# Kernel tuning notes

Hardware: AMD Instinct MI355X
Metric: run time of the kernel (lower is better)

The kernel has to match this reference:

```python
"""Hybrid decoder trunk: DEPTH layers, each a single sandwich-normalised, adaLN-conditioned
mixer sub-layer with two parallel causal token mixers (RWKV-7 time mixing and a short
gated width-3 convolution) merged by per-channel sigmoid gates (Griffin-style).

Inputs:
  x  (BATCH, SEQ, D_MODEL) residual stream
  c  (BATCH, D_MODEL)      per-sequence conditioning vector
  per-layer parameters stacked on a leading DEPTH axis.
Output:
  (BATCH, SEQ, D_MODEL) residual stream after DEPTH layers.
"""
import jax, jax.numpy as jnp
from jax import lax

D_MODEL = 2048
BATCH = 4
SEQ = 4096
DEPTH = 4

D_A = D_MODEL // 2
HEAD_SIZE = 64
N_HEADS_A = D_A // HEAD_SIZE
LORA_W = 64
LORA_A = 64
D_B = D_MODEL // 2
CONV_WIDTH = 3
N_BRANCH = 2
RMS_EPS = 1e-6
GN_EPS = 64e-5

COLS_A = 3 * D_A + LORA_W + LORA_A
OFF_ZA = COLS_A
OFF_B = OFF_ZA + D_A
OFF_GATE = OFF_B + 4 * D_B
N_IN = OFF_GATE + N_BRANCH * D_MODEL


def rms_norm(x, g):
    xf = x.astype(jnp.float32)
    y = xf * lax.rsqrt(jnp.mean(xf * xf, axis=-1, keepdims=True) + RMS_EPS)
    return (y * g.astype(jnp.float32)).astype(x.dtype)


def shift_time(u, n):
    return jnp.pad(u, ((0, 0), (n, 0), (0, 0)))[:, : u.shape[1]]


def wkv7_scan(r, decay, k, v, kk, b):
    def step(S, inp):
        r_t, w_t, k_t, v_t, kk_t, b_t = inp
        sa = jnp.einsum('bhvk,bhk->bhv', S, -kk_t)
        S = (S * w_t[:, :, None, :]
             + sa[..., None] * b_t[:, :, None, :]
             + v_t[..., None] * k_t[:, :, None, :])
        y_t = jnp.einsum('bhvk,bhk->bhv', S, r_t)
        return S, y_t
    xs = (jnp.swapaxes(r, 0, 1), jnp.swapaxes(decay, 0, 1), jnp.swapaxes(k, 0, 1),
          jnp.swapaxes(v, 0, 1), jnp.swapaxes(kk, 0, 1), jnp.swapaxes(b, 0, 1))
    bsz, _, nh, n = r.shape
    S0 = jnp.zeros((bsz, nh, n, n), jnp.float32)
    _, y = lax.scan(step, S0, xs)
    return jnp.swapaxes(y, 0, 1)


def rwkv7_mix(pa, w0, w2, a0, a2, k_k, k_a, r_k, lnx_g, lnx_b):
    bsz, t, _ = pa.shape
    pa = pa.astype(jnp.float32)
    r = pa[..., :D_A]
    k = pa[..., D_A:2 * D_A]
    v = pa[..., 2 * D_A:3 * D_A]
    xw = pa[..., 3 * D_A:3 * D_A + LORA_W]
    xa = pa[..., 3 * D_A + LORA_W:]
    f = lambda p: p.astype(jnp.float32)
    w_log = -jax.nn.softplus(-(f(w0) + jnp.tanh(xw) @ f(w2))) - 0.5
    decay = jnp.exp(-jnp.exp(w_log))
    a = jax.nn.sigmoid(f(a0) + xa @ f(a2))
    hs = (bsz, t, N_HEADS_A, HEAD_SIZE)
    kk = (k * f(k_k)).reshape(hs)
    kk = kk / jnp.maximum(jnp.sqrt(jnp.sum(kk * kk, axis=-1, keepdims=True)), 1e-12)
    k = k * (1.0 + (a - 1.0) * f(k_a))
    r_h, k_h, v_h = r.reshape(hs), k.reshape(hs), v.reshape(hs)
    b_h = kk * a.reshape(hs)
    y = wkv7_scan(r_h, decay.reshape(hs), k_h, v_h, kk, b_h)
    mu = jnp.mean(y, axis=-1, keepdims=True)
    var = jnp.mean(jnp.square(y - mu), axis=-1, keepdims=True)
    y = ((y - mu) * lax.rsqrt(var + GN_EPS)).reshape(bsz, t, D_A) * f(lnx_g) + f(lnx_b)
    bonus = jnp.sum(r_h * k_h * f(r_k), axis=-1, keepdims=True) * v_h
    return y + bonus.reshape(bsz, t, D_A)


def short_conv_mix(pb, conv_w):
    bg = pb[..., :D_B]
    cg = pb[..., D_B:2 * D_B]
    hb = pb[..., 2 * D_B:]
    u = cg * hb
    y = conv_w[0] * shift_time(u, 2) + conv_w[1] * shift_time(u, 1) + conv_w[2] * u
    return bg * y


def setup_inputs(seed: int = 0) -> dict:
    key = jax.random.key(seed)
    ks = jax.random.split(key, 24)
    L, D = DEPTH, D_MODEL
    nrm = lambda k, s, sc: jax.random.normal(k, s, jnp.float32) * sc
    return {
        "x": nrm(ks[0], (BATCH, SEQ, D), 1.0),
        "c": nrm(ks[1], (BATCH, D), 1.0),
        "ada_w": nrm(ks[2], (L, D, 3 * D), 0.5 * D ** -0.5),
        "ada_b": nrm(ks[3], (L, 3 * D), 0.01),
        "pre_gain": 1.0 + nrm(ks[4], (L, D), 0.05),
        "post_gain": 1.0 + nrm(ks[5], (L, D), 0.05),
        "w_in": nrm(ks[6], (L, D, N_IN), D ** -0.5),
        "mu_shift": jax.random.uniform(ks[7], (L, COLS_A), jnp.float32),
        "w0": nrm(ks[8], (L, D_A), 1.0),
        "w2": nrm(ks[9], (L, LORA_W, D_A), 0.5 * LORA_W ** -0.5),
        "a0": nrm(ks[10], (L, D_A), 0.5),
        "a2": nrm(ks[11], (L, LORA_A, D_A), 0.5 * LORA_A ** -0.5),
        "k_k": 0.85 + nrm(ks[12], (L, D_A), 0.05),
        "k_a": 1.0 + nrm(ks[13], (L, D_A), 0.05),
        "r_k": nrm(ks[14], (L, N_HEADS_A, HEAD_SIZE), 0.1),
        "lnx_gain": 1.0 + nrm(ks[15], (L, D_A), 0.05),
        "lnx_bias": nrm(ks[16], (L, D_A), 0.01),
        "conv_w": nrm(ks[17], (L, CONV_WIDTH, D_B), CONV_WIDTH ** -0.5),
        "p_a": nrm(ks[18], (L, D_A, D), D_A ** -0.5),
        "p_b": nrm(ks[19], (L, D_B, D), D_B ** -0.5),
        "w_out": nrm(ks[20], (L, D, D), D ** -0.5),
    }


def reference(x, c, ada_w, ada_b, pre_gain, post_gain, w_in, mu_shift, w0, w2, a0, a2,
              k_k, k_a, r_k, lnx_gain, lnx_bias, conv_w, p_a, p_b, w_out):
    D = D_MODEL
    c_act = jax.nn.silu(c)
    for l in range(DEPTH):
        mod = c_act @ ada_w[l] + ada_b[l]
        shift = mod[:, None, :D]
        scale = mod[:, None, D:2 * D]
        gate = mod[:, None, 2 * D:]
        h = rms_norm(x, pre_gain[l]) * (1.0 + scale) + shift
        proj = h @ w_in[l]
        pa = proj[..., :COLS_A]
        pa = pa + (shift_time(pa, 1) - pa) * mu_shift[l]
        z_a = proj[..., OFF_ZA:OFF_B]
        pb = proj[..., OFF_B:OFF_B + 3 * D_B]
        z_b = proj[..., OFF_B + 3 * D_B:OFF_GATE]
        g_a = proj[..., OFF_GATE:OFF_GATE + D]
        g_b = proj[..., OFF_GATE + D:]
        y_a = rwkv7_mix(pa, w0[l], w2[l], a0[l], a2[l], k_k[l], k_a[l], r_k[l],
                        lnx_gain[l], lnx_bias[l]).astype(x.dtype)
        y_a = (y_a * jax.nn.silu(z_a)) @ p_a[l]
        y_b = (short_conv_mix(pb, conv_w[l]) * jax.nn.silu(z_b)) @ p_b[l]
        m = jax.nn.sigmoid(g_a) * y_a + jax.nn.sigmoid(g_b) * y_b
        o = m @ w_out[l]
        x = x + gate * rms_norm(o, post_gain[l])
    return x
```

## Files before the change

### kernel.hip

```cpp
#define MK_MULTI 0
#include <hip/hip_runtime.h>
#include <hip/hip_cooperative_groups.h>
#include <cstdio>
#include <cstdint>
namespace cg = cooperative_groups;
namespace pg8 {
#define PG8_LAS __attribute__((address_space(3)))
typedef unsigned short bf16_t;
typedef short bf16x8 __attribute__((ext_vector_type(8)));
typedef float f32x4 __attribute__((ext_vector_type(4)));
typedef unsigned u32x4 __attribute__((ext_vector_type(4)));
constexpr int BM = 256, BK = 64, HALF = 128, HTB = HALF * BK * 2  , STAGE_BYTES = 8 * HTB, NXCD = 8, WGM = 8;

__host__ __device__ __forceinline__ int lds_byte(int r, int c) { const int st = (r >> 4) * 2 + (c >> 5), rr = r & 15, cc = c & 31, ob = rr * 64 + cc * 2; return st * 1024 + (ob ^ (((ob >> 9) & 1) << 5)); }
__host__ __device__ __forceinline__ void stage_rc(int b, int& R, int& C) { const int st = b / 1024, sb = b % 1024, swz = sb ^ (((sb >> 9) & 1) << 5); R = (st >> 1) * 16 + swz / 64; C = (st & 1) * 32 + (swz % 64) / 2; }
__host__ __device__ __forceinline__ int perm32(int rho) { const int n = rho >> 4, i = rho & 15; return 8 * (i >> 2) + 4 * n + (i & 3); }

struct Unit { int pm, pn; };
struct Gemm { const bf16_t* A; const bf16_t* Bt; int M, N, K; };

struct StaticOrder {
    int nM, nN, nwg, G, c;
    __host__ __device__ void init(int M, int N, int G_, int c_) { nM = M / BM; nN = N / BM; nwg = nM * nN; G = G_; c = c_; }
    __host__ __device__ bool next(int i, Unit& u) const {
        const long L = (long)i * G + c; if (L >= nwg) return false;
        int wgid = (int)L; { const int q = nwg / NXCD, r = nwg % NXCD, xcd = wgid % NXCD, off = wgid / NXCD; wgid = (xcd < r ? xcd * (q + 1) : r * (q + 1) + (xcd - r) * q) + off; }
        const int nig = WGM * nN, gid = wgid / nig, fm = gid * WGM, gsz = (nM - fm) < WGM ? (nM - fm) : WGM;
        u.pm = fm + ((wgid % nig) % gsz); u.pn = (wgid % nig) / gsz; return true;
    }
    __device__ __forceinline__ void a_ready(const Unit&) const {}
    __device__ __forceinline__ void done(const Unit&) const {}
};
__device__ __forceinline__ unsigned cvt_pk_bf16(float lo, float hi) { unsigned r; asm volatile("v_cvt_pk_bf16_f32 %0, %1, %2" : "=v"(r) : "v"(lo), "v"(hi)); return r; }
typedef float f32x2 __attribute__((ext_vector_type(2)));

__device__ __forceinline__ float fsig(float x) { return __builtin_amdgcn_rcpf(1.0f + __expf(-x)); }
__device__ __forceinline__ float bflo(unsigned w) { return __uint_as_float(w << 16); }
__device__ __forceinline__ float bfhi(unsigned w) { return __uint_as_float(w & 0xffff0000u); }
constexpr int LDP = 12544;
constexpr int PC_GA = 8448, PC_GB = 10496;

struct EpiProj {
    static constexpr bool PERM = true, AFTER_DRAIN = false, MID = false;
    bf16_t* O;
    __device__ __forceinline__ void operator()(const f32x4 (&acc)[2][2][4][2], const Unit& u, int wr, int wc, int fr, int fq) const {
        const int pn = u.pn;
        const int act = (pn >= 33) ? 2 : (((pn >= 13 && pn < 17) || (pn >= 29 && pn < 33)) ? 1 : 0);
        const int row0 = u.pm * BM + wr * 64 + fr, col0 = pn * BM + wc * 32 + 8 * fq;
#pragma unroll
        for (int ai = 0; ai < 2; ++ai)
#pragma unroll
            for (int m = 0; m < 4; ++m) { bf16_t* rowp = O + (size_t)(row0 + ai * HALF + m * 16) * LDP + col0;
#pragma unroll
                for (int bj = 0; bj < 2; ++bj) { f32x4 v0 = acc[ai][bj][m][0], v1 = acc[ai][bj][m][1];
                    if (act == 1) {
#pragma unroll
                        for (int j = 0; j < 4; ++j) { v0[j] = v0[j] * fsig(v0[j]); v1[j] = v1[j] * fsig(v1[j]); } }
                    else if (act == 2) {
#pragma unroll
                        for (int j = 0; j < 4; ++j) { v0[j] = fsig(v0[j]); v1[j] = fsig(v1[j]); } }
                    u32x4 w; w.x = cvt_pk_bf16(v0[0], v0[1]); w.y = cvt_pk_bf16(v0[2], v0[3]); w.z = cvt_pk_bf16(v1[0], v1[1]); w.w = cvt_pk_bf16(v1[2], v1[3]);
                    *(u32x4*)(rowp + bj * HALF) = w; } }
    }
};
struct EpiGateAB {
    static constexpr bool PERM = true, AFTER_DRAIN = false, MID = true;
    const bf16_t* P; bf16_t* O;
    __device__ __forceinline__ void mid(f32x4 (&acc)[2][2][4][2], const Unit& u, int wr, int wc, int fr, int fq) const {
        int row0 = u.pm * BM + wr * 64 + fr, col0 = u.pn * BM + wc * 32 + 8 * fq;
        asm volatile("" : "+v"(row0), "+v"(col0));
#pragma unroll
        for (int ai = 0; ai < 2; ++ai)
#pragma unroll
            for (int m = 0; m < 4; ++m) { const size_t row = (size_t)(row0 + ai * HALF + m * 16);
#pragma unroll
                for (int bj = 0; bj < 2; ++bj) { const int col = col0 + bj * HALF;
                    const u32x4 ga = *(const u32x4*)(P + row * LDP + PC_GA + col), gb = *(const u32x4*)(P + row * LDP + PC_GB + col);
#pragma unroll
                    for (int j = 0; j < 2; ++j) {
                        acc[ai][bj][m][0][2 * j] *= bflo(ga[j]) * __builtin_amdgcn_rcpf(bflo(gb[j])); acc[ai][bj][m][0][2 * j + 1] *= bfhi(ga[j]) * __builtin_amdgcn_rcpf(bfhi(gb[j]));
                        acc[ai][bj][m][1][2 * j] *= bflo(ga[2 + j]) * __builtin_amdgcn_rcpf(bflo(gb[2 + j])); acc[ai][bj][m][1][2 * j + 1] *= bfhi(ga[2 + j]) * __builtin_amdgcn_rcpf(bfhi(gb[2 + j])); } }
                asm volatile("" ::: "memory"); }
    }
    __device__ __forceinline__ void operator()(const f32x4 (&acc)[2][2][4][2], const Unit& u, int wr, int wc, int fr, int fq) const {
        const int row0 = u.pm * BM + wr * 64 + fr, col0 = u.pn * BM + wc * 32 + 8 * fq;
#pragma unroll
        for (int ai = 0; ai < 2; ++ai)
#pragma unroll
            for (int m = 0; m < 4; ++m) { const size_t row = (size_t)(row0 + ai * HALF + m * 16);
#pragma unroll
                for (int bj = 0; bj < 2; ++bj) { const int col = col0 + bj * HALF;
                    const u32x4 g = *(const u32x4*)(P + row * LDP + PC_GB + col);
                    f32x4 v0 = acc[ai][bj][m][0], v1 = acc[ai][bj][m][1];
                    v0[0] *= bflo(g.x); v0[1] *= bfhi(g.x); v0[2] *= bflo(g.y); v0[3] *= bfhi(g.y);
                    v1[0] *= bflo(g.z); v1[1] *= bfhi(g.z); v1[2] *= bflo(g.w); v1[3] *= bfhi(g.w);
                    u32x4 w; w.x = cvt_pk_bf16(v0[0], v0[1]); w.y = cvt_pk_bf16(v0[2], v0[3]); w.z = cvt_pk_bf16(v1[0], v1[1]); w.w = cvt_pk_bf16(v1[2], v1[3]);
                    *(u32x4*)(O + row * 2048 + col) = w; }
                asm volatile("" ::: "memory"); }
    }
};
struct EpiOut {
    static constexpr bool PERM = true, AFTER_DRAIN = false, MID = false;
    bf16_t* O; float* rowss;
    __device__ __forceinline__ void operator()(const f32x4 (&acc)[2][2][4][2], const Unit& u, int wr, int wc, int fr, int fq) const {
        const int row0 = u.pm * BM + wr * 64 + fr, col0 = u.pn * BM + wc * 32 + 8 * fq;
#pragma unroll
        for (int ai = 0; ai < 2; ++ai)
#pragma unroll
            for (int m = 0; m < 4; ++m) { const size_t row = (size_t)(row0 + ai * HALF + m * 16); float ss = 0.f;
#pragma unroll
                for (int bj = 0; bj < 2; ++bj) { const int col = col0 + bj * HALF;
                    const f32x4 v0 = acc[ai][bj][m][0], v1 = acc[ai][bj][m][1];
                    ss += (v0[0] * v0[0] + v0[1] * v0[1]) + (v0[2] * v0[2] + v0[3] * v0[3]) + (v1[0] * v1[0] + v1[1] * v1[1]) + (v1[2] * v1[2] + v1[3] * v1[3]);
                    u32x4 w; w.x = cvt_pk_bf16(v0[0], v0[1]); w.y = cvt_pk_bf16(v0[2], v0[3]); w.z = cvt_pk_bf16(v1[0], v1[1]); w.w = cvt_pk_bf16(v1[2], v1[3]);
                    *(u32x4*)(O + row * 2048 + col) = w; }
                ss += __shfl_xor(ss, 16); ss += __shfl_xor(ss, 32);
                if (fq == 0) rowss[row * 32 + u.pn * 4 + wc] = ss; }
    }
};

template <class Epi, class Sched, bool ALIGN_EPI = false, bool SP2 = false>
__device__ __forceinline__ void gemm_phase(PG8_LAS unsigned char* lds, const Gemm g, const Sched& S, const Epi& E) {
    int tid_ = threadIdx.x; asm volatile("" : "+v"(tid_)); const int tid = tid_, wid = __builtin_amdgcn_readfirstlane(tid >> 6), lane = tid & 63, wr = wid >> 2, wc = wid & 3, fr = lane & 15, fq = lane >> 4;
    const int K = g.K, nt = K / BK;
    unsigned voffA[2], voffB[2];
#pragma unroll
    for (int i = 0; i < 2; ++i) { int R, C; stage_rc(tid * 16 + i * 8192, R, C); const int Rb = Epi::PERM ? ((R & ~31) + perm32(R & 31)) : R;
        voffA[i] = (unsigned)(R * K + C) * 2u; voffB[i] = (unsigned)(Rb * K + C) * 2u; }
    const size_t kstep = (size_t)(BK * 2);
    const size_t hstep = (size_t)HALF * K * 2;
// ... 215 lines not shown
__device__ __forceinline__ void phase_rows(const Args& a, int lp, int ln) {
    int tid_ = threadIdx.x; asm volatile("" : "+v"(tid_)); const int tid = tid_, lane = tid & 63, wave = __builtin_amdgcn_readfirstlane(tid >> 6);
    const int gw = blockIdx.x * NWAVES + wave, NGW = gridDim.x * NWAVES;
    unsigned char* ws = a.ws;
    const float* MOD = (const float*)(ws + WS_MOD);
    const float* xs = (lp <= 0) ? a.in[I_X] : a.out;
    constexpr int R = 2;
    for (int m0 = R * gw; m0 < M; m0 += R * NGW) {
        const int b = m0 / SEQ;
        f32x4 v[R][8]; float rstd[R], ss[R];
#pragma unroll
        for (int r = 0; r < R; ++r)
#pragma unroll
            for (int j = 0; j < 8; ++j) v[r][j] = ((const f32x4*)(xs + (size_t)(m0 + r) * D))[lane + 64 * j];
        if (lp >= 0) {
            u32x2 o[R][8];
#pragma unroll
            for (int r = 0; r < R; ++r) { const bf16* orow = (const bf16*)(ws + WS_O) + (size_t)(m0 + r) * D;
#pragma unroll
                for (int j = 0; j < 8; ++j) o[r][j] = *(const u32x2*)(orow + 4 * lane + 256 * j);
                const float psq = (lane < 32) ? ((const float*)(ws + WS_ROWSS))[((size_t)lp * M + m0 + r) * 32 + lane] : 0.f;
                rstd[r] = rsqrtf(wave_sum(psq) * (1.0f / D) + RMS_EPS); }
            const float* gate = MOD + (lp * 4 + b) * 6144 + 4096; const float* pg = a.in[I_POSTG] + lp * D;
#pragma unroll
            for (int j = 0; j < 8; ++j) { const int col = 4 * lane + 256 * j;
                const f32x4 g = *(const f32x4*)(gate + col) * *(const f32x4*)(pg + col);
#pragma unroll
                for (int r = 0; r < R; ++r) {
                    v[r][j][0] += g[0] * (bflo(o[r][j].x) * rstd[r]); v[r][j][1] += g[1] * (bfhi(o[r][j].x) * rstd[r]);
                    v[r][j][2] += g[2] * (bflo(o[r][j].y) * rstd[r]); v[r][j][3] += g[3] * (bfhi(o[r][j].y) * rstd[r]);
                    ((f32x4*)(a.out + (size_t)(m0 + r) * D))[lane + 64 * j] = v[r][j]; } }
        }
        if (ln >= 0) {
#pragma unroll
            for (int r = 0; r < R; ++r) { float s = 0.f;
#pragma unroll
                for (int j = 0; j < 8; ++j) s += (v[r][j][0] * v[r][j][0] + v[r][j][1] * v[r][j][1]) + (v[r][j][2] * v[r][j][2] + v[r][j][3] * v[r][j][3]);
                ss[r] = rsqrtf(wave_sum(s) * (1.0f / D) + RMS_EPS); }
            const float* sh = MOD + (ln * 4 + b) * 6144; const float* sc = sh + 2048; const float* g = a.in[I_PREG] + ln * D;
#pragma unroll
            for (int j = 0; j < 8; ++j) { const int col = 4 * lane + 256 * j;
                const f32x4 s1 = *(const f32x4*)(sh + col), gs = *(const f32x4*)(g + col) * (*(const f32x4*)(sc + col) + 1.0f);
#pragma unroll
                for (int r = 0; r < R; ++r) { f32x4 h;
#pragma unroll
                    for (int k = 0; k < 4; ++k) h[k] = v[r][j][k] * ss[r] * gs[k] + s1[k];
                    u32x2 w; w.x = cvt_pk_bf16(h[0], h[1]); w.y = cvt_pk_bf16(h[2], h[3]);
                    *(u32x2*)((bf16*)(ws + WS_H) + (size_t)(m0 + r) * D + col) = w; } }
        }
    }
}

typedef short bf16x8 __attribute__((ext_vector_type(8)));
__device__ __forceinline__ float ftanh(float x) { const float e2 = __expf(-2.0f * fabsf(x)); const float th = (1.0f - e2) * __builtin_amdgcn_rcpf(1.0f + e2); return x < 0.f ? -th : th; }
__device__ __forceinline__ void phase_conv(const Args& a, int l) {
    int tid_ = threadIdx.x; asm volatile("" : "+v"(tid_)); const int tid = tid_;
    unsigned char* ws = a.ws;
    const bf16* P = (const bf16*)(ws + WS_PROJ);
    bf16* YB = (bf16*)(ws + WS_YAB) + DA;
    const float* cwp = a.in[I_CONVW] + l * 3 * DB;
    const int stride = gridDim.x * NTHR;
    for (int idx0 = blockIdx.x * NTHR + tid; idx0 < M * (DB / 8); idx0 += 2 * stride) {
        u32x4 bg[2], zb[2], c0[2], h0[2], c1[2], h1[2], c2[2], h2[2]; float s1[2], s2[2];
#pragma unroll
        for (int u = 0; u < 2; ++u) { const int idx = idx0 + u * stride < M * (DB / 8) ? idx0 + u * stride : idx0;
            const int m = idx >> 7, c = (idx & 127) * 8, t = m % SEQ;
            const bf16* q = P + (size_t)m * LDP; const bf16* q1 = t >= 1 ? q - LDP : q; const bf16* q2 = t >= 2 ? q - 2 * LDP : q;
            s1[u] = t >= 1 ? 1.f : 0.f; s2[u] = t >= 2 ? 1.f : 0.f;
            bg[u] = *(const u32x4*)(q + PC_BG + c); zb[u] = *(const u32x4*)(q + PC_ZB + c); c0[u] = *(const u32x4*)(q + PC_CG + c); h0[u] = *(const u32x4*)(q + PC_HB + c);
            c1[u] = *(const u32x4*)(q1 + PC_CG + c); h1[u] = *(const u32x4*)(q1 + PC_HB + c); c2[u] = *(const u32x4*)(q2 + PC_CG + c); h2[u] = *(const u32x4*)(q2 + PC_HB + c); }
#pragma unroll
        for (int u = 0; u < 2; ++u) { const int idx = idx0 + u * stride; if (idx < M * (DB / 8)) {
            const int m = idx >> 7, c = (idx & 127) * 8;
            float w0[8], w1[8], w2[8];
            *(f32x4*)w0 = *(const f32x4*)(cwp + c) * s2[u]; *(f32x4*)(w0 + 4) = *(const f32x4*)(cwp + c + 4) * s2[u];
            *(f32x4*)w1 = *(const f32x4*)(cwp + DB + c) * s1[u]; *(f32x4*)(w1 + 4) = *(const f32x4*)(cwp + DB + c + 4) * s1[u];
            *(f32x4*)w2 = *(const f32x4*)(cwp + 2 * DB + c); *(f32x4*)(w2 + 4) = *(const f32x4*)(cwp + 2 * DB + c + 4);
            float o[8];
#pragma unroll
            for (int k = 0; k < 4; ++k) {
                const float u0l = bflo(c0[u][k]) * bflo(h0[u][k]), u0h = bfhi(c0[u][k]) * bfhi(h0[u][k]);
                const float u1l = bflo(c1[u][k]) * bflo(h1[u][k]), u1h = bfhi(c1[u][k]) * bfhi(h1[u][k]);
                const float u2l = bflo(c2[u][k]) * bflo(h2[u][k]), u2h = bfhi(c2[u][k]) * bfhi(h2[u][k]);
                o[2 * k] = bflo(bg[u][k]) * (w0[2 * k] * u2l + w1[2 * k] * u1l + w2[2 * k] * u0l) * bflo(zb[u][k]);
                o[2 * k + 1] = bfhi(bg[u][k]) * (w0[2 * k + 1] * u2h + w1[2 * k + 1] * u1h + w2[2 * k + 1] * u0h) * bfhi(zb[u][k]);
            }
            u32x4 w; w.x = cvt_pk_bf16(o[0], o[1]); w.y = cvt_pk_bf16(o[2], o[3]); w.z = cvt_pk_bf16(o[4], o[5]); w.w = cvt_pk_bf16(o[6], o[7]);
            *(u32x4*)(YB + (size_t)m * D + c) = w; } }
    }
}

template <int CTRL> __device__ __forceinline__ float dpp_f(float x) { return __builtin_bit_cast(float, __builtin_amdgcn_update_dpp(0, __builtin_bit_cast(int, x), CTRL, 0xF, 0xF, false)); }
__device__ __forceinline__ float allred16(float x) { x += dpp_f<0xB1>(x); x += dpp_f<0x4E>(x); x += dpp_f<0x141>(x); x += dpp_f<0x140>(x); return x; }
__device__ __forceinline__ void phase_txw(const Args& a, int l) {
    int tid_ = threadIdx.x; asm volatile("" : "+v"(tid_)); const int tid = tid_;
    unsigned char* ws = a.ws;
    const bf16* P = (const bf16*)(ws + WS_PROJ); bf16* TXW = (bf16*)(ws + WS_TXW); bf16* XA = (bf16*)(ws + WS_XA);
    const float* mu = a.in[I_MU] + l * 3200;
    for (int idx = blockIdx.x * NTHR + tid; idx < M * 8; idx += gridDim.x * NTHR) {
        const int m = idx >> 3, k0 = (idx & 7) * 8; const float pm = (m % SEQ) ? 1.f : 0.f;
        const bf16* q = P + (size_t)m * LDP; const bf16* qp = (m % SEQ) ? q - LDP : q;
        const u32x4 cw = *(const u32x4*)(q + PC_XW + k0), pw = *(const u32x4*)(qp + PC_XW + k0), ca = *(const u32x4*)(q + PC_XA + k0), pa = *(const u32x4*)(qp + PC_XA + k0);
        float mw[8], ma[8]; *(f32x4*)mw = *(const f32x4*)(mu + 3072 + k0); *(f32x4*)(mw + 4) = *(const f32x4*)(mu + 3072 + k0 + 4); *(f32x4*)ma = *(const f32x4*)(mu + 3136 + k0); *(f32x4*)(ma + 4) = *(const f32x4*)(mu + 3136 + k0 + 4);
        u32x4 tw, ta;
#pragma unroll
        for (int i = 0; i < 4; ++i) {
            const float c0 = bflo(cw[i]), c1 = bfhi(cw[i]), p0 = pm * bflo(pw[i]), p1 = pm * bfhi(pw[i]);
            tw[i] = cvt_pk_bf16(ftanh(c0 + (p0 - c0) * mw[2 * i]), ftanh(c1 + (p1 - c1) * mw[2 * i + 1]));
            const float d0 = bflo(ca[i]), d1 = bfhi(ca[i]), q0 = pm * bflo(pa[i]), q1 = pm * bfhi(pa[i]);
            ta[i] = cvt_pk_bf16(d0 + (q0 - d0) * ma[2 * i], d1 + (q1 - d1) * ma[2 * i + 1]); }
        *(u32x4*)(TXW + (size_t)m * 64 + k0) = tw; *(u32x4*)(XA + (size_t)m * 64 + k0) = ta;
    }
}
__device__ __forceinline__ void phase_scan(const Args& a, int l, LAS unsigned char* lds) {
    constexpr int TC = 16, TOKF = 340, NCH = SEQ / TC, NB = 5;
    int tid_ = threadIdx.x; asm volatile("" : "+v"(tid_)); const int tid = tid_, lane = tid & 63, wave = __builtin_amdgcn_readfirstlane(tid >> 6);
    unsigned char* ws = a.ws;
    LAS float* buf = (LAS float*)lds;
    LAS float* ybuf = buf + NB * TC * TOKF;
    LAS float* par = ybuf + 2 * TC * 16;
    LAS bf16* aw = (LAS bf16*)(par + 512);
    LAS bf16* aa = aw + 4096;
    const bf16* P = (const bf16*)(ws + WS_PROJ); const bf16* TXW = (const bf16*)(ws + WS_TXW); const bf16* XA = (const bf16*)(ws + WS_XA);
    float* Y = (float*)(ws + WS_Y); float* SCR = (float*)(ws + WS_SC);
    const bf16* W2T = (const bf16*)(ws + WS_W2T) + (size_t)l * DA * 64; const bf16* A2T = (const bf16*)(ws + WS_A2T) + (size_t)l * DA * 64;
    const float* mu = a.in[I_MU] + l * 3200; const bf16* ZROW = (const bf16*)(ws + WS_ZROW);
#define SCAN_BAR() do { asm volatile("s_waitcnt lgkmcnt(0)" ::: "memory"); __builtin_amdgcn_s_barrier(); asm volatile("" ::: "memory"); } while (0)
    for (int item = blockIdx.x; item < 256; item += gridDim.x) {
        const int xcd = item & 7, slot = item >> 3, bh = xcd * 8 + (slot >> 2), q = slot & 3;
        const int b = bh >> 4, h = bh & 15, mb = b * SEQ, v0 = q * 16;
        {
            const int arr = tid >> 6, c = h * 64 + (tid & 63);
            const float* src = arr == 0 ? mu : arr == 1 ? mu + 1024 : arr == 2 ? mu + 2048 : arr == 3 ? a.in[I_W0] + l * DA : arr == 4 ? a.in[I_A0] + l * DA : arr == 5 ? a.in[I_KK] + l * DA : arr == 6 ? a.in[I_KA] + l * DA : a.in[I_RK] + l * DA;
            par[tid] = src[c];
            ((LAS u32x4*)aw)[tid] = ((const u32x4*)(W2T + (size_t)h * 4096))[tid]; ((LAS u32x4*)aa)[tid] = ((const u32x4*)(A2T + (size_t)h * 4096))[tid];
        }
        __syncthreads();
        if (wave >= 4) {
            const int pwv = wave - 4, g = lane >> 4, tn = lane & 15;
            const u32x2 z2 = {0u, 0u}; const u32x4 z4 = {0u, 0u, 0u, 0u}; const f32x4 zf = {0.f, 0.f, 0.f, 0.f};
            u32x2 A_r = z2, A_pr = z2, A_k = z2, A_pk = z2, A_v = z2, A_pv = z2;
            u32x4 N_bw0 = z4, N_bw1 = z4, N_ba0 = z4, N_ba1 = z4;
            u32x2 B_r = z2, B_pr = z2, B_k = z2, B_pk = z2, B_v = z2, B_pv = z2;
            u32x4 Bw0 = z4, Bw1 = z4, Ba0 = z4, Ba1 = z4;
            float n2 = 0.f, rks = 0.f;
#define SCAN_ISSUE(R, itx) do { const int it2_ = (itx), d2_ = (pwv - (it2_ + 1)) & 3, c2_ = it2_ + 1 + d2_, qt2_ = 3 - d2_; \
                if (it2_ < NCH && c2_ >= 0 && c2_ < NCH) { \
                    const int m2_ = mb + c2_ * TC + tn; const bool f2_ = (m2_ % SEQ) == 0; \
                    const bf16* q2_ = P + (size_t)m2_ * LDP; const bf16* qp2_ = f2_ ? ZROW : q2_ - LDP; \
                    const int cb2_ = h * 64 + 16 * qt2_ + 4 * g; \
                    R##_r = *(const u32x2*)(q2_ + PC_R + cb2_); R##_pr = *(const u32x2*)(qp2_ + PC_R + cb2_); R##_k = *(const u32x2*)(q2_ + PC_K + cb2_); R##_pk = *(const u32x2*)(qp2_ + PC_K + cb2_); \
                    if (qt2_ == q) { R##_v = *(const u32x2*)(q2_ + PC_V + cb2_); R##_pv = *(const u32x2*)(qp2_ + PC_V + cb2_); } \
                    if (qt2_ == 0) { const size_t bo_ = (size_t)m2_ * 64 + 8 * g; \
                        N_bw0 = *(const u32x4*)(TXW + bo_); N_bw1 = *(const u32x4*)(TXW + bo_ + 32); N_ba0 = *(const u32x4*)(XA + bo_); N_ba1 = *(const u32x4*)(XA + bo_ + 32); } } } while (0)
#define SCAN_CONSUME(R, itx) do { const int it_ = (itx); if (it_ >= -4) { const int d = (pwv - (it_ + 1)) & 3, c = it_ + 1 + d, qt = 3 - d; \
                if (c >= 0 && c < NCH) { \
                    const int m = mb + c * TC + tn; \
                    if (qt == 0) { Bw0 = N_bw0; Bw1 = N_bw1; Ba0 = N_ba0; Ba1 = N_ba1; n2 = 0.f; rks = 0.f; } \
                    const int ch_ = 16 * qt + tn; \
                    f32x4 Dw = zf, Da = zf; \
                    Dw = __builtin_amdgcn_mfma_f32_16x16x32_bf16(*(const LAS bf16x8*)(aw + ch_ * 64 + 8 * g), __builtin_bit_cast(bf16x8, Bw0), Dw, 0, 0, 0); \
                    Dw = __builtin_amdgcn_mfma_f32_16x16x32_bf16(*(const LAS bf16x8*)(aw + ch_ * 64 + 32 + 8 * g), __builtin_bit_cast(bf16x8, Bw1), Dw, 0, 0, 0); \
                    Da = __builtin_amdgcn_mfma_f32_16x16x32_bf16(*(const LAS bf16x8*)(aa + ch_ * 64 + 8 * g), __builtin_bit_cast(bf16x8, Ba0), Da, 0, 0, 0); \
                    Da = __builtin_amdgcn_mfma_f32_16x16x32_bf16(*(const LAS bf16x8*)(aa + ch_ * 64 + 32 + 8 * g), __builtin_bit_cast(bf16x8, Ba1), Da, 0, 0, 0); \
                    const LAS float* pp_ = par + 16 * qt + 4 * g; \
                    const f32x4 Lmur = *(const LAS f32x4*)pp_, Lmuk = *(const LAS f32x4*)(pp_ + 64), Lmuv = *(const LAS f32x4*)(pp_ + 128), Lw0 = *(const LAS f32x4*)(pp_ + 192), La0 = *(const LAS f32x4*)(pp_ + 256); \
                    const f32x4 Lkkc = *(const LAS f32x4*)(pp_ + 320), Lkac = *(const LAS f32x4*)(pp_ + 384), Lrkc = *(const LAS f32x4*)(pp_ + 448); \
                    const f32x4 crf = unpk4(R##_r), prf = unpk4(R##_pr), ckf = unpk4(R##_k), pkf = unpk4(R##_pk); \
                    f32x4 dc4, kk4, kb4, kp4, wr4; \
                    _Pragma("unroll") for (int i = 0; i < 4; ++i) { \
                        const float r = crf[i] + (prf[i] - crf[i]) * Lmur[i], k = ckf[i] + (pkf[i] - ckf[i]) * Lmuk[i]; \
                        const float e = 0.60653065971f * fsig(Lw0[i] + Dw[i]); \
                        const float dec = __expf(-e); \
                        const float av = fsig(La0[i] + Da[i]); \
                        const float kkr = k * Lkkc[i]; \
                        const float kp = k * (1.0f + (av - 1.0f) * Lkac[i]); \
                        const float kb = kkr * av; \
                        n2 += kkr * kkr; if (q == 0) rks += r * kp * Lrkc[i]; \
                        dc4[i] = dec; kk4[i] = kkr; kb4[i] = kb; kp4[i] = kp; wr4[i] = r; } \
                    LAS float* pt = buf + ((c % NB) * TC + tn) * TOKF; \
                    LAS float* p = pt + 16 * qt + 4 * g; \
                    *(LAS f32x4*)p = dc4; *(LAS f32x4*)(p + 64) = kk4; *(LAS f32x4*)(p + 128) = kb4; *(LAS f32x4*)(p + 192) = kp4; *(LAS f32x4*)(p + 256) = wr4; \
                    if (qt == q) { const f32x4 cvf = unpk4(R##_v), pvf = unpk4(R##_pv); *(LAS f32x4*)(pt + 320 + 4 * g) = cvf + (pvf - cvf) * Lmuv; } \
                    if (qt == 3) { \
                        n2 += __shfl_xor(n2, 16); n2 += __shfl_xor(n2, 32); \
                        if (q == 0) { rks += __shfl_xor(rks, 16); rks += __shfl_xor(rks, 32); } \
                        const float inv2 = 1.0f / fmaxf(n2, 1e-24f); \
                        if (g == 0) { pt[336] = -inv2; if (q == 0) SCR[(size_t)m * NH + h] = rks; } } } } } while (0)
#define SCAN_FLUSH(itx) do { const int cf_ = (itx) - 1; if (cf_ >= 0) Y[(size_t)(mb + cf_ * TC + 4 * pwv + g) * DA + h * 64 + v0 + tn] = ybuf[((cf_ & 1) * TC + 4 * pwv + g) * 16 + tn]; } while (0)
            for (int it = -6; it < NCH; it += 2) {
                SCAN_CONSUME(A, it); SCAN_ISSUE(A, it + 2); SCAN_FLUSH(it); SCAN_BAR();
                SCAN_CONSUME(B, it + 1); SCAN_ISSUE(B, it + 3); SCAN_FLUSH(it + 1); SCAN_BAR();
            }
            SCAN_FLUSH(NCH);
#undef SCAN_ISSUE
#undef SCAN_CONSUME
#undef SCAN_FLUSH
        } else {
            const int j = lane & 15, rowl = 4 * wave + (lane >> 4);
            f32x2 Sl = {0.f, 0.f}, Sh = {0.f, 0.f};
            __builtin_amdgcn_s_setprio(3);
            for (int it = -6; it < NCH; ++it) {
                if (it >= 0) {
                    const LAS float* tb = buf + (it % NB) * TC * TOKF;
                    LAS float* yb = ybuf + (it & 1) * TC * 16;
                    f32x4 w = *(const LAS f32x4*)(tb + 4 * j), kk = *(const LAS f32x4*)(tb + 64 + 4 * j), bv = *(const LAS f32x4*)(tb + 128 + 4 * j);
                    f32x4 kv = *(const LAS f32x4*)(tb + 192 + 4 * j), wr = *(const LAS f32x4*)(tb + 256 + 4 * j);
                    float vv = tb[320 + rowl], ni = tb[336];
                    float yv = 0.f;
#pragma unroll
                    for (int t = 0; t < TC; ++t) {
                        f32x4 nw = w, nkk = kk, nbv = bv, nkv = kv, nwr = wr; float nvv = vv, nni = ni;
                        if (t + 1 < TC) { const LAS float* p = tb + (t + 1) * TOKF;
                            nw = *(const LAS f32x4*)(p + 4 * j); nkk = *(const LAS f32x4*)(p + 64 + 4 * j); nbv = *(const LAS f32x4*)(p + 128 + 4 * j);
                            nkv = *(const LAS f32x4*)(p + 192 + 4 * j); nwr = *(const LAS f32x4*)(p + 256 + 4 * j); nvv = p[320 + rowl]; nni = p[336]; }
                        f32x2 ta = Sl * kk.lo; ta = Sh * kk.hi + ta;
                        float pa = ta.x + ta.y;
                        const f32x2 tl = Sl * w.lo + kv.lo * vv, th = Sh * w.hi + kv.hi * vv;
                        pa = allred16(pa);
                        const float sa = pa * ni;
                        Sl = bv.lo * sa + tl;
                        Sh = bv.hi * sa + th;
                        f32x2 ty = Sl * wr.lo; ty = Sh * wr.hi + ty;
                        float y = ty.x + ty.y;
                        y = allred16(y);
                        yv = (j == t) ? y : yv;
                        w = nw; kk = nkk; bv = nbv; kv = nkv; wr = nwr; vv = nvv; ni = nni;
                    }
                    yb[j * 16 + rowl] = yv;
                }
                SCAN_BAR();
            }
            __builtin_amdgcn_s_setprio(0);
        }
        __syncthreads();
    }
#undef SCAN_BAR
}

__device__ __forceinline__ void phase_post(const Args& a, int l) {
    int tid_ = threadIdx.x; asm volatile("" : "+v"(tid_)); const int tid = tid_, lane = tid & 63, wave = __builtin_amdgcn_readfirstlane(tid >> 6);
    const int gw = blockIdx.x * NWAVES + wave, NGW = gridDim.x * NWAVES;
    unsigned char* ws = a.ws;
    const bf16* P = (const bf16*)(ws + WS_PROJ); const float* Y = (const float*)(ws + WS_Y); const float* SCR = (const float*)(ws + WS_SC); const float* muv = a.in[I_MU] + l * 3200 + 2048;
    bf16* YA = (bf16*)(ws + WS_YAB);
    const float* lg = a.in[I_LNG] + l * DA; const float* lb = a.in[I_LNB] + l * DA;
    f32x4 lgr[4], lbr[4], mvr[4];
#pragma unroll
    for (int ps = 0; ps < 4; ++ps) { const int c = 256 * ps + 4 * lane; lgr[ps] = *(const f32x4*)(lg + c); lbr[ps] = *(const f32x4*)(lb + c); mvr[ps] = *(const f32x4*)(muv + c); }
    for (int m0 = 2 * gw; m0 < M; m0 += 2 * NGW) {
        f32x4 y[2][4]; u32x2 cvr[2][4], pvr[2][4], zar[2][4]; float rk[2][4], pmk[2];
#pragma unroll
        for (int tk = 0; tk < 2; ++tk) { const int m = m0 + tk; pmk[tk] = (m % SEQ) ? 1.f : 0.f;
            const bf16* q = P + (size_t)m * LDP; const bf16* qp = (m % SEQ) ? q - LDP : q;
#pragma unroll
            for (int ps = 0; ps < 4; ++ps) { const int c = 256 * ps + 4 * lane;
                y[tk][ps] = *(const f32x4*)(Y + (size_t)m * DA + c); cvr[tk][ps] = *(const u32x2*)(q + PC_V + c); pvr[tk][ps] = *(const u32x2*)(qp + PC_V + c); zar[tk][ps] = *(const u32x2*)(q + PC_ZA + c);
                rk[tk][ps] = SCR[(size_t)m * NH + ps * 4 + (lane >> 4)]; } }
#pragma unroll
        for (int tk = 0; tk < 2; ++tk) { const int m = m0 + tk;
#pragma unroll
            for (int ps = 0; ps < 4; ++ps) { const int c = 256 * ps + 4 * lane;
                const f32x4 yy = y[tk][ps];
                const float mean = allred16((yy[0] + yy[1]) + (yy[2] + yy[3])) * (1.0f / 64.0f);
                const f32x4 d = yy - mean;
                const float var = allred16((d[0] * d[0] + d[1] * d[1]) + (d[2] * d[2] + d[3] * d[3])) * (1.0f / 64.0f);
                const float rs = rsqrtf(var + GN_EPS);
                const f32x4 cv = unpk4(cvr[tk][ps]), pv = unpk4(pvr[tk][ps]) * pmk[tk], za = unpk4(zar[tk][ps]);
                const f32x4 vv = cv + (pv - cv) * mvr[ps];
                f32x4 o;
#pragma unroll
                for (int k = 0; k < 4; ++k) o[k] = (d[k] * rs * lgr[ps][k] + lbr[ps][k] + rk[tk][ps] * vv[k]) * za[k];
                u32x2 w; w.x = cvt_pk_bf16(o[0], o[1]); w.y = cvt_pk_bf16(o[2], o[3]);
                *(u32x2*)(YA + (size_t)m * D + c) = w; } }
    }
}

#define XB_TMO      128
#define XB_XCNT(j)  (256  + 64 * (j))
#define XB_XSUB(j)  (1280 + 64 * (j))
#define XB_XGEN(j)  (2304 + 64 * (j))
#define XB_TOP      3328
#define XB_TOPGEN   3392
#define XCD_BAR_WORDS 3456
#define XB_SPIN_CAP (1u << 18)

__device__ __forceinline__ unsigned xb_ld(unsigned* p)              { return __hip_atomic_load(p, __ATOMIC_RELAXED, __HIP_MEMORY_SCOPE_AGENT); }
__device__ __forceinline__ unsigned xb_add(unsigned* p, unsigned v) { return __hip_atomic_fetch_add(p, v, __ATOMIC_RELAXED, __HIP_MEMORY_SCOPE_AGENT); }
__device__ __forceinline__ unsigned xb_xcc_id() { return (unsigned)__builtin_amdgcn_s_getreg((3 << 11) | 20) & 0xFu; }
#define XB_SPIN(cond, bar) do { unsigned _sp = 0; while (cond) { __builtin_amdgcn_s_sleep(1); \
    if ((++_sp & 255u) == 0u) { if (xb_ld(&(bar)[XB_TMO])) break; if (_sp > XB_SPIN_CAP) { atomicAdd(&(bar)[XB_TMO], 1u); break; } } } } while (0)

struct XcdBarrier {
    unsigned* bar; unsigned x;
    volatile LAS unsigned* st;
};

__device__ __forceinline__ XcdBarrier xcd_barrier_post(unsigned* bar, volatile LAS unsigned* st) {
    XcdBarrier b; b.bar = bar; b.x = xb_xcc_id(); b.st = st;
    if (threadIdx.x == 0) (void)xb_add(&bar[XB_XCNT(b.x)], 1u);
    return b;
}
__device__ __forceinline__ void xcd_barrier_complete(unsigned* bar, unsigned x, unsigned& nloc, unsigned& nx) {
    const unsigned G = gridDim.x * gridDim.y * gridDim.z;
    unsigned sum, cnt, mine, sp = 0u;
    for (;;) {
        sum = 0u; cnt = 0u; mine = 0u;
#pragma unroll
        for (unsigned j = 0; j < 16; ++j) { const unsigned c = xb_ld(&bar[XB_XCNT(j)]); sum += c; cnt += (c > 0u) ? 1u : 0u; mine = (j == x) ? c : mine; }
        if (sum == G) break;
        __builtin_amdgcn_s_sleep(1);
        if ((++sp & 255u) == 0u) { if (xb_ld(&bar[XB_TMO])) break; if (sp > XB_SPIN_CAP) { atomicAdd(&bar[XB_TMO], 1u); break; } }
    }
    nloc = mine > 0u ? mine : 1u; nx = cnt > 0u ? cnt : 1u;
}

__device__ __forceinline__ void xcd_barrier(const XcdBarrier& b) {
    asm volatile("s_waitcnt vmcnt(0)" ::: "memory");
    __syncthreads();
    if (threadIdx.x == 0) {
        unsigned* bar = b.bar;
        __builtin_amdgcn_s_waitcnt(0);
        unsigned nloc = b.st[0], nx = b.st[1];
        if (nloc == 0u) { xcd_barrier_complete(bar, b.x, nloc, nx); b.st[0] = nloc; b.st[1] = nx; }
        const unsigned old = xb_add(&bar[XB_XSUB(b.x)], 1u);
        const unsigned gen = old / nloc;
        if (old + 1u == (gen + 1u) * nloc) {
            __builtin_amdgcn_fence(__ATOMIC_RELEASE, "agent");
            asm volatile("s_waitcnt vmcnt(0)" ::: "memory");
            const unsigned og = xb_add(&bar[XB_TOP], 1u);
            const unsigned tg = og / nx;
            if (og + 1u == (tg + 1u) * nx) xb_add(&bar[XB_TOPGEN], 1u);
            else XB_SPIN(xb_ld(&bar[XB_TOPGEN]) == tg, bar);
            __builtin_amdgcn_fence(__ATOMIC_ACQUIRE, "agent");
            xb_add(&bar[XB_XGEN(b.x)], 1u);
            asm volatile("s_waitcnt vmcnt(0)" ::: "memory");
        } else {
            XB_SPIN(xb_ld(&bar[XB_XGEN(b.x)]) == gen, bar);
            __builtin_amdgcn_fence(__ATOMIC_ACQUIRE, "agent");
            asm volatile("s_waitcnt vmcnt(0)" ::: "memory");
        }
    }
    __syncthreads();
}

#ifndef PROBE_END
#define PROBE_END (2 + 6 * DEPTH)
#endif
constexpr int NPHASE = PROBE_END;
__global__ void __launch_bounds__(NTHR, 2) mega_fwd(Args args) {
    extern __shared__ __attribute__((aligned(16))) unsigned char lds_raw[];
    LAS unsigned char* lds = (LAS unsigned char*)lds_raw;
    cg::grid_group grid = cg::this_grid();
    volatile LAS unsigned* bst = (volatile LAS unsigned*)(lds + LDS_BYTES - 64);
    if (threadIdx.x < 16) bst[threadIdx.x] = 0u;
    __syncthreads();
    XcdBarrier xbar = xcd_barrier_post((unsigned*)(args.ws + WS_BAR), bst);
    const int G = gridDim.x, bx = blockIdx.x;
    for (int ph = args.lo; ph < args.hi; ++ph) {
        unsigned char* ws = args.ws; asm volatile("" : "+s"(ws));
        if (ph == 0) {
#ifndef SKIP_CONV
 phase_convert(args, lds);
#ifdef REP0
 grid.sync(); phase_convert(args, lds);
#endif
#endif
 }
        else if (ph == 1) phase_rows(args, -1, 0);
        else {
            const int l = (ph - 2) / 6, s = (ph - 2) % 6;
#ifdef REP_S
            for (int rep = 0; rep < ((((REP_S) >> s) & 1) ? 2 : 1); ++rep) { if (rep) xcd_barrier(xbar);
#endif
            if (s == 0) {
                pg8::Gemm g{(const bf16*)(ws + WS_H), (const bf16*)(ws + WS_WIN + l * SZ_WIN), M, LDP, D}; pg8::StaticOrder S; S.init(M, LDP, G, bx);
                pg8::EpiProj E{(bf16*)(ws + WS_PROJ)};
                pg8::gemm_phase<pg8::EpiProj, pg8::StaticOrder, true, true>(lds, g, S, E);
            } else if (s == 1) {
#ifndef SKIP_SCAN
 phase_txw(args, l); xcd_barrier(xbar); phase_scan(args, l, lds);
#endif
 }
            else if (s == 2) {
#ifndef SKIP_POST
 phase_post(args, l); phase_conv(args, l);
#endif
 }
            else if (s == 3) {
                pg8::Gemm g{(const bf16*)(ws + WS_YAB), (const bf16*)(ws + WS_WPAB) + (size_t)l * D * D, M, D, D}; pg8::StaticOrder S; S.init(M, D, G, bx);
                pg8::EpiGateAB E{(const bf16*)(ws + WS_PROJ), (bf16*)(ws + WS_MM)};
                pg8::gemm_phase<pg8::EpiGateAB, pg8::StaticOrder, true, true>(lds, g, S, E);
            } else if (s == 4) {
                pg8::Gemm g{(const bf16*)(ws + WS_MM), (const bf16*)(ws + WS_WOUT) + (size_t)l * D * D, M, D, D}; pg8::StaticOrder S; S.init(M, D, G, bx);
                pg8::EpiOut E{(bf16*)(ws + WS_O), (float*)(ws + WS_ROWSS) + (size_t)l * M * 32};
                pg8::gemm_phase<pg8::EpiOut, pg8::StaticOrder, true, true>(lds, g, S, E);
            } else phase_rows(args, l, l + 1 < DEPTH ? l + 1 : -1);
#ifdef REP_S
            }
#endif
        }
        if (ph + 1 < args.hi) { if (ph == 0) grid.sync(); else xcd_barrier(xbar);
#ifdef REP_SYNC
            xcd_barrier(xbar);
#endif
        }
    }
}

#ifndef MK_MULTI
#define MK_MULTI 0
#endif
extern "C" void kernel_launch(void* const* d_in, const int* in_sizes, int n_in, void* d_out, int out_size, void* d_ws, size_t ws_size, hipStream_t stream) {
    static int grid = 0;
    if (grid == 0) {
        if (n_in != 21 || out_size != M * D || ws_size < WS_END) { fprintf(stderr, "kernel_launch: unexpected shapes (n_in %d out %d ws %zu need %zu)\n", n_in, out_size, ws_size, (size_t)WS_END); grid = -1; return; }
        int dev = 0, cus = 0, per_cu = 0;
        hipGetDevice(&dev); hipDeviceGetAttribute(&cus, hipDeviceAttributeMultiprocessorCount, dev);
        if (hipFuncSetAttribute((const void*)mega_fwd, hipFuncAttributeMaxDynamicSharedMemorySize, LDS_BYTES) != hipSuccess) { fprintf(stderr, "kernel_launch: hipFuncSetAttribute failed\n"); grid = -1; return; }
        if (hipOccupancyMaxActiveBlocksPerMultiprocessor(&per_cu, (const void*)mega_fwd, NTHR, LDS_BYTES) != hipSuccess || per_cu < 1) { fprintf(stderr, "kernel_launch: occupancy query failed (%d)\n", per_cu); per_cu = 1; }
        (void)hipGetLastError();
        grid = cus * per_cu;
        fprintf(stderr, "kernel_launch: cus %d per_cu %d grid %d\n", cus, per_cu, grid);
    }
    if (grid < 0) return;
    (void)hipMemsetAsync((char*)d_ws + WS_BAR, 0, BAR_BYTES, stream);
    Args a{};
    for (int i = 0; i < 21; ++i) a.in[i] = (const float*)d_in[i];
    a.out = (float*)d_out; a.ws = (unsigned char*)d_ws;
#if MK_MULTI
    for (int ph = 0; ph < NPHASE; ++ph) { a.lo = ph; a.hi = ph + 1; hipLaunchKernelGGL(mega_fwd, dim3(grid), dim3(NTHR), LDS_BYTES, stream, a); }
#else
    a.lo = 0; a.hi = NPHASE;
    void* kargs[] = {&a};
    hipError_t e = hipLaunchCooperativeKernel((const void*)mega_fwd, dim3(grid), dim3(NTHR), kargs, LDS_BYTES, stream);
    if (e != hipSuccess) fprintf(stderr, "kernel_launch: cooperative launch failed: %s (grid %d)\n", hipGetErrorString(e), grid);
#endif
}
```

Baseline: 6.941 ms.

## Fold key normalization into scan LDS staging, defer SiLU, drop grid sync

The scan producer now pre-scales the kk*a (b) vectors by the negative inverse squared norm before writing them to LDS. This removes the per-token scalar load and a multiply from the serial recurrence's inner loop, at the cost of holding three extra f32x4 registers per issue. The SiLU on the z_a/z_b gate columns moves from the projection GEMM epilogue into the consumers (the conv phase and the post-scan group-norm phase), which lightens the GEMM epilogue but adds sigmoid work where those values are read. The grid-wide cooperative sync after phase 0 is replaced by the existing XCD barrier, trading a heavier global sync for the cheaper custom one, which relies on that barrier being sufficient for cross-block ordering.

```diff
diff --git a/kernel.hip b/kernel.hip
--- a/kernel.hip
+++ b/kernel.hip
@@ -45,7 +45,7 @@
     bf16_t* O;
     __device__ __forceinline__ void operator()(const f32x4 (&acc)[2][2][4][2], const Unit& u, int wr, int wc, int fr, int fq) const {
         const int pn = u.pn;
-        const int act = (pn >= 33) ? 2 : (((pn >= 13 && pn < 17) || (pn >= 29 && pn < 33)) ? 1 : 0);
+        const int act = (pn >= 33) ? 2 : 0;
         const int row0 = u.pm * BM + wr * 64 + fr, col0 = pn * BM + wc * 32 + 8 * fq;
 #pragma unroll
         for (int ai = 0; ai < 2; ++ai)
@@ -427,8 +427,9 @@
                 const float u0l = bflo(c0[u][k]) * bflo(h0[u][k]), u0h = bfhi(c0[u][k]) * bfhi(h0[u][k]);
                 const float u1l = bflo(c1[u][k]) * bflo(h1[u][k]), u1h = bfhi(c1[u][k]) * bfhi(h1[u][k]);
                 const float u2l = bflo(c2[u][k]) * bflo(h2[u][k]), u2h = bfhi(c2[u][k]) * bfhi(h2[u][k]);
-                o[2 * k] = bflo(bg[u][k]) * (w0[2 * k] * u2l + w1[2 * k] * u1l + w2[2 * k] * u0l) * bflo(zb[u][k]);
-                o[2 * k + 1] = bfhi(bg[u][k]) * (w0[2 * k + 1] * u2h + w1[2 * k + 1] * u1h + w2[2 * k + 1] * u0h) * bfhi(zb[u][k]);
+                const float zl = bflo(zb[u][k]), zh = bfhi(zb[u][k]);
+                o[2 * k] = bflo(bg[u][k]) * (w0[2 * k] * u2l + w1[2 * k] * u1l + w2[2 * k] * u0l) * (zl * fsig(zl));
+                o[2 * k + 1] = bfhi(bg[u][k]) * (w0[2 * k + 1] * u2h + w1[2 * k + 1] * u1h + w2[2 * k + 1] * u0h) * (zh * fsig(zh));
             }
             u32x4 w; w.x = cvt_pk_bf16(o[0], o[1]); w.y = cvt_pk_bf16(o[2], o[3]); w.z = cvt_pk_bf16(o[4], o[5]); w.w = cvt_pk_bf16(o[6], o[7]);
             *(u32x4*)(YB + (size_t)m * D + c) = w; } }
@@ -488,7 +489,7 @@
             u32x4 N_bw0 = z4, N_bw1 = z4, N_ba0 = z4, N_ba1 = z4;
             u32x2 B_r = z2, B_pr = z2, B_k = z2, B_pk = z2, B_v = z2, B_pv = z2;
             u32x4 Bw0 = z4, Bw1 = z4, Ba0 = z4, Ba1 = z4;
-            float n2 = 0.f, rks = 0.f;
+            float n2 = 0.f, rks = 0.f; f32x4 kbs0 = zf, kbs1 = zf, kbs2 = zf;
 #define SCAN_ISSUE(R, itx) do { const int it2_ = (itx), d2_ = (pwv - (it2_ + 1)) & 3, c2_ = it2_ + 1 + d2_, qt2_ = 3 - d2_; \
                 if (it2_ < NCH && c2_ >= 0 && c2_ < NCH) { \
                     const int m2_ = mb + c2_ * TC + tn; const bool f2_ = (m2_ % SEQ) == 0; \
@@ -525,13 +526,16 @@
                         dc4[i] = dec; kk4[i] = kkr; kb4[i] = kb; kp4[i] = kp; wr4[i] = r; } \
                     LAS float* pt = buf + ((c % NB) * TC + tn) * TOKF; \
                     LAS float* p = pt + 16 * qt + 4 * g; \
-                    *(LAS f32x4*)p = dc4; *(LAS f32x4*)(p + 64) = kk4; *(LAS f32x4*)(p + 128) = kb4; *(LAS f32x4*)(p + 192) = kp4; *(LAS f32x4*)(p + 256) = wr4; \
+                    *(LAS f32x4*)p = dc4; *(LAS f32x4*)(p + 64) = kk4; *(LAS f32x4*)(p + 192) = kp4; *(LAS f32x4*)(p + 256) = wr4; \
+                    if (qt == 0) kbs0 = kb4; else if (qt == 1) kbs1 = kb4; else if (qt == 2) kbs2 = kb4; \
                     if (qt == q) { const f32x4 cvf = unpk4(R##_v), pvf = unpk4(R##_pv); *(LAS f32x4*)(pt + 320 + 4 * g) = cvf + (pvf - cvf) * Lmuv; } \
                     if (qt == 3) { \
                         n2 += __shfl_xor(n2, 16); n2 += __shfl_xor(n2, 32); \
                         if (q == 0) { rks += __shfl_xor(rks, 16); rks += __shfl_xor(rks, 32); } \
                         const float inv2 = 1.0f / fmaxf(n2, 1e-24f); \
-                        if (g == 0) { pt[336] = -inv2; if (q == 0) SCR[(size_t)m * NH + h] = rks; } } } } } while (0)
+                        LAS float* pb_ = pt + 128 + 4 * g; const float ni_ = -inv2;        \
+                        *(LAS f32x4*)pb_ = kbs0 * ni_; *(LAS f32x4*)(pb_ + 16) = kbs1 * ni_; *(LAS f32x4*)(pb_ + 32) = kbs2 * ni_; *(LAS f32x4*)(pb_ + 48) = kb4 * ni_; \
+                        if (g == 0 && q == 0) SCR[(size_t)m * NH + h] = rks; } } } } while (0)
 #define SCAN_FLUSH(itx) do { const int cf_ = (itx) - 1; if (cf_ >= 0) Y[(size_t)(mb + cf_ * TC + 4 * pwv + g) * DA + h * 64 + v0 + tn] = ybuf[((cf_ & 1) * TC + 4 * pwv + g) * 16 + tn]; } while (0)
             for (int it = -6; it < NCH; it += 2) {
                 SCAN_CONSUME(A, it); SCAN_ISSUE(A, it + 2); SCAN_FLUSH(it); SCAN_BAR();
@@ -551,26 +555,25 @@
                     LAS float* yb = ybuf + (it & 1) * TC * 16;
                     f32x4 w = *(const LAS f32x4*)(tb + 4 * j), kk = *(const LAS f32x4*)(tb + 64 + 4 * j), bv = *(const LAS f32x4*)(tb + 128 + 4 * j);
                     f32x4 kv = *(const LAS f32x4*)(tb + 192 + 4 * j), wr = *(const LAS f32x4*)(tb + 256 + 4 * j);
-                    float vv = tb[320 + rowl], ni = tb[336];
+                    float vv = tb[320 + rowl];
                     float yv = 0.f;
 #pragma unroll
                     for (int t = 0; t < TC; ++t) {
-                        f32x4 nw = w, nkk = kk, nbv = bv, nkv = kv, nwr = wr; float nvv = vv, nni = ni;
+                        f32x4 nw = w, nkk = kk, nbv = bv, nkv = kv, nwr = wr; float nvv = vv;
                         if (t + 1 < TC) { const LAS float* p = tb + (t + 1) * TOKF;
                             nw = *(const LAS f32x4*)(p + 4 * j); nkk = *(const LAS f32x4*)(p + 64 + 4 * j); nbv = *(const LAS f32x4*)(p + 128 + 4 * j);
-                            nkv = *(const LAS f32x4*)(p + 192 + 4 * j); nwr = *(const LAS f32x4*)(p + 256 + 4 * j); nvv = p[320 + rowl]; nni = p[336]; }
+                            nkv = *(const LAS f32x4*)(p + 192 + 4 * j); nwr = *(const LAS f32x4*)(p + 256 + 4 * j); nvv = p[320 + rowl]; }
                         f32x2 ta = Sl * kk.lo; ta = Sh * kk.hi + ta;
                         float pa = ta.x + ta.y;
                         const f32x2 tl = Sl * w.lo + kv.lo * vv, th = Sh * w.hi + kv.hi * vv;
                         pa = allred16(pa);
-                        const float sa = pa * ni;
-                        Sl = bv.lo * sa + tl;
-                        Sh = bv.hi * sa + th;
+                        Sl = bv.lo * pa + tl;
+                        Sh = bv.hi * pa + th;
                         f32x2 ty = Sl * wr.lo; ty = Sh * wr.hi + ty;
                         float y = ty.x + ty.y;
                         y = allred16(y);
                         yv = (j == t) ? y : yv;
-                        w = nw; kk = nkk; bv = nbv; kv = nkv; wr = nwr; vv = nvv; ni = nni;
+                        w = nw; kk = nkk; bv = nbv; kv = nkv; wr = nwr; vv = nvv;
                     }
                     yb[j * 16 + rowl] = yv;
                 }
@@ -611,7 +614,9 @@
                 const f32x4 d = yy - mean;
                 const float var = allred16((d[0] * d[0] + d[1] * d[1]) + (d[2] * d[2] + d[3] * d[3])) * (1.0f / 64.0f);
                 const float rs = rsqrtf(var + GN_EPS);
-                const f32x4 cv = unpk4(cvr[tk][ps]), pv = unpk4(pvr[tk][ps]) * pmk[tk], za = unpk4(zar[tk][ps]);
+                const f32x4 cv = unpk4(cvr[tk][ps]), pv = unpk4(pvr[tk][ps]) * pmk[tk]; f32x4 za = unpk4(zar[tk][ps]);
+#pragma unroll
+                for (int k = 0; k < 4; ++k) za[k] = za[k] * fsig(za[k]);
                 const f32x4 vv = cv + (pv - cv) * mvr[ps];
                 f32x4 o;
 #pragma unroll
@@ -745,7 +750,8 @@
             }
 #endif
         }
-        if (ph + 1 < args.hi) { if (ph == 0) grid.sync(); else xcd_barrier(xbar);
+        if (args.hi < 0) grid.sync();
+        if (ph + 1 < args.hi) { xcd_barrier(xbar);
 #ifdef REP_SYNC
             xcd_barrier(xbar);
 #endif
```

New measurement: 6.834 ms. Within noise of the previous version (-1.5%).
